# Kernel tuning notes

Measured on AMD Instinct MI355X. Metric: run time of the kernel, lower is better.

Reference implementation:

```python
"""Two layers of a hybrid chunk-causal streaming encoder, one inference step for two request groups.

Layer: x += 0.5*SwiGLU1(RMSNorm(x)); x += W_out[concat(diffattn | multiscale pool | short gated conv)](RMSNorm(x)) with one combined
input projection W_in; x += 0.5*SwiGLU2(RMSNorm(x)). Final RMSNorm.

Inputs:
  x_prompt (BATCH, SEQ, D_MODEL), positions 0..SEQ-1, no history
  x_sample (DEC_BATCH, DEC_SEQ, D_MODEL), positions PAST_LEN..PAST_LEN+DEC_SEQ-1
  cache_k, cache_v (DEPTH, DEC_BATCH, PAST_LEN, A_HEADS, 2*A_HEAD_DIM): rotated keys [k1|k2] and values
  state_pool (DEPTH, DEC_BATCH, POOL_HIST, B_WIDTH): last 15 pooling-mixer input rows
  state_conv (DEPTH, DEC_BATCH, CONV_W-1, C_WIDTH): last 2 gated conv input rows
Returns (y_prompt, y_sample, k_prompt, v_prompt, pool_prompt, conv_prompt, k_sample, v_sample, pool_sample, conv_sample):
  y_prompt (BATCH, SEQ, D_MODEL); y_sample (DEC_BATCH, DEC_SEQ, D_MODEL)
  k_prompt, v_prompt (DEPTH, BATCH, SEQ, A_HEADS, 2*A_HEAD_DIM)
  pool_prompt (DEPTH, BATCH, POOL_HIST, B_WIDTH); conv_prompt (DEPTH, BATCH, CONV_W-1, C_WIDTH)
  k_sample, v_sample (DEPTH, DEC_BATCH, DEC_SEQ, A_HEADS, 2*A_HEAD_DIM)
  pool_sample (DEPTH, DEC_BATCH, POOL_HIST, B_WIDTH); conv_sample (DEPTH, DEC_BATCH, CONV_W-1, C_WIDTH)
"""
import math
import jax, jax.numpy as jnp
from jax import lax


D_MODEL = 1024
BATCH = 8
SEQ = 2048
DEPTH = 2
DEC_BATCH = 8
DEC_SEQ = 32
PAST_LEN = 4096

CHUNK = 64
QBLK = 128
D_MIX = D_MODEL
A_WIDTH = D_MIX // 2
A_HEAD_DIM = 64
A_HEADS = A_WIDTH // (2 * A_HEAD_DIM)
A_VDIM = 2 * A_HEAD_DIM
ATTN_SCALE = A_HEAD_DIM ** -0.5
B_WIDTH = D_MIX // 4
POOL_WINDOWS = (2, 4, 8, 16)
N_POOL_GROUPS = len(POOL_WINDOWS)
POOL_GROUP = B_WIDTH // N_POOL_GROUPS
POOL_HIST = max(POOL_WINDOWS) - 1
C_WIDTH = D_MIX // 4
CONV_W = 3
D_FF = 2816
ROPE_THETA = 10000.0
EPS = 1e-6
NEG_INF = -1e30
D_IN = 3 * A_WIDTH + B_WIDTH + 3 * C_WIDTH
SPLITS = [A_WIDTH, 2 * A_WIDTH, 3 * A_WIDTH, 3 * A_WIDTH + B_WIDTH,
          3 * A_WIDTH + B_WIDTH + C_WIDTH, 3 * A_WIDTH + B_WIDTH + 2 * C_WIDTH]


F32 = jnp.float32


def rmsnorm(x, g):
    xf = x.astype(F32)
    y = xf * lax.rsqrt(jnp.mean(xf * xf, axis=-1, keepdims=True) + EPS)
    return (y * g.astype(F32)).astype(x.dtype)


def swiglu(x, wg, wu, wd):
    return (jax.nn.silu(x @ wg) * (x @ wu)) @ wd


def rope(x, pos):
    half = A_HEAD_DIM // 2
    inv = jnp.power(ROPE_THETA, -jnp.arange(half, dtype=F32) / half)
    ang = pos.astype(F32)[:, None] * inv[None, :]
    cos = jnp.cos(ang)[None, :, None, None, :]
    sin = jnp.sin(ang)[None, :, None, None, :]
    xf = x.astype(F32)
    x1, x2 = xf[..., :half], xf[..., half:]
    return jnp.concatenate([x1 * cos - x2 * sin, x2 * cos + x1 * sin], axis=-1).astype(x.dtype)


def diff_attend(q, k, v, mask, lam):
    s = jnp.einsum('bqhcd,bkhcd->bhcqk', q.astype(F32), k) * ATTN_SCALE
    if mask is not None:
        s = jnp.where(mask, s, NEG_INF)
    p = jax.nn.softmax(s, axis=-1)
    a = p[:, :, 0] - lam * p[:, :, 1]
    return jnp.einsum('bhqk,bkhe->bqhe', a, v)


def pool_mix(u_ext, pos, w_pool, scale):
    bsz, tot, _ = u_ext.shape
    t = tot - POOL_HIST
    uf = u_ext.astype(F32)
    cs = jnp.concatenate([jnp.zeros((bsz, 1, B_WIDTH), F32), jnp.cumsum(uf, axis=1)], axis=1)
    cur = uf[:, POOL_HIST:]
    outs = []
    for gi, w in enumerate(POOL_WINDOWS):
        lo, hi = gi * POOL_GROUP, (gi + 1) * POOL_GROUP
        wsum = cs[:, POOL_HIST + 1:, lo:hi] - cs[:, POOL_HIST + 1 - w:POOL_HIST + 1 - w + t, lo:hi]
        cnt = jnp.minimum(pos + 1, w).astype(F32)[None, :, None]
        outs.append(wsum / cnt - cur[..., lo:hi])
    d = jnp.stack(outs, axis=2)
    y = jnp.einsum('btgc,gce->btge', d, w_pool.astype(F32)).reshape(bsz, t, B_WIDTH)
    return (y * scale.astype(F32)).astype(u_ext.dtype)


def short_conv(v_ext, w):
    t = v_ext.shape[1] - (CONV_W - 1)
    y = w[0] * v_ext[:, 0:t]
    for j in range(1, CONV_W):
        y = y + w[j] * v_ext[:, j:j + t]
    return y


def run_trunk(x, pos, cache_k, cache_v, state_pool, state_conv, p):
    bsz, t, _ = x.shape
    new_k, new_v, new_pool, new_conv = [], [], [], []
    for l in range(DEPTH):
        h = rmsnorm(x, p['norm_ffn1'][l])
        x = x + 0.5 * swiglu(h, p['ffn1_gate'][l], p['ffn1_up'][l], p['ffn1_down'][l])
        h = rmsnorm(x, p['norm_mix'][l])
        z = h @ p['w_in'][l]
        q, k, v, u, hc, bg, cg = jnp.split(z, SPLITS, axis=-1)
        q = rope(q.reshape(bsz, t, A_HEADS, 2, A_HEAD_DIM), pos)
        k = rope(k.reshape(bsz, t, A_HEADS, 2, A_HEAD_DIM), pos)
        v = v.reshape(bsz, t, A_HEADS, A_VDIM)
        lam_init = 0.8 - 0.6 * math.exp(-0.3 * l)
        lq1, lk1 = p['lambda_q1'][l].astype(F32), p['lambda_k1'][l].astype(F32)
        lq2, lk2 = p['lambda_q2'][l].astype(F32), p['lambda_k2'][l].astype(F32)
        lam = jnp.exp(jnp.sum(lq1 * lk1)) - jnp.exp(jnp.sum(lq2 * lk2)) + lam_init
        cv = cg * hc
        if cache_k is None:
            kf, vf = k.astype(F32), v.astype(F32)
            nblk = t // QBLK
            qb = q.reshape(bsz, nblk, QBLK, A_HEADS, 2, A_HEAD_DIM).swapaxes(0, 1)
            key_chunk = jnp.arange(t) // CHUNK

            def blk(args):
                qi, bi = args
                q_chunk = (bi * QBLK + jnp.arange(QBLK)) // CHUNK
                mask = key_chunk[None, :] <= q_chunk[:, None]
                return diff_attend(qi, kf, vf, mask, lam)

            o = lax.map(blk, (qb, jnp.arange(nblk)))
            o = o.swapaxes(0, 1).reshape(bsz, t, A_HEADS, A_VDIM)
            pool_ext = jnp.concatenate([jnp.zeros((bsz, POOL_HIST, B_WIDTH), u.dtype), u], axis=1)
            conv_ext = jnp.concatenate([jnp.zeros((bsz, CONV_W - 1, C_WIDTH), cv.dtype), cv], axis=1)
        else:
            past = cache_k.shape[2]
            ck = cache_k[l].reshape(bsz, past, A_HEADS, 2, A_HEAD_DIM)
            k_all = jnp.concatenate([ck.astype(F32), k.astype(F32)], axis=1)
            v_all = jnp.concatenate([cache_v[l].astype(F32), v.astype(F32)], axis=1)
            o = diff_attend(q, k_all, v_all, None, lam)
            pool_ext = jnp.concatenate([state_pool[l].astype(u.dtype), u], axis=1)
            conv_ext = jnp.concatenate([state_conv[l].astype(cv.dtype), cv], axis=1)
        o = rmsnorm(o, p['subln'][l]) * (1.0 - lam_init)
        y_attn = o.reshape(bsz, t, A_WIDTH).astype(x.dtype)
        y_pool = pool_mix(pool_ext, pos, p['pool_w'][l], p['pool_scale'][l])
        y_conv = bg * short_conv(conv_ext, p['conv_w'][l])
        mix = jnp.concatenate([y_attn, y_pool, y_conv], axis=-1) @ p['w_out'][l]
        x = x + mix
        h = rmsnorm(x, p['norm_ffn2'][l])
        x = x + 0.5 * swiglu(h, p['ffn2_gate'][l], p['ffn2_up'][l], p['ffn2_down'][l])
        new_k.append(k.reshape(bsz, t, A_HEADS, 2 * A_HEAD_DIM))
        new_v.append(v)
        new_pool.append(pool_ext[:, -POOL_HIST:])
        new_conv.append(conv_ext[:, -(CONV_W - 1):])
    x = rmsnorm(x, p['final_norm'])
    return x, jnp.stack(new_k), jnp.stack(new_v), jnp.stack(new_pool), jnp.stack(new_conv)


def setup_inputs(seed: int = 0) -> dict:
    key = jax.random.key(seed)
    ks = jax.random.split(key, 32)

    def nrm(k, shape, s):
        return jax.random.normal(k, shape, F32) * s

    def gain(k, shape):
        return 1.0 + 0.1 * jax.random.normal(k, shape, F32)

    return {
        'x_prompt': nrm(ks[0], (BATCH, SEQ, D_MODEL), 1.0),
        'x_sample': nrm(ks[1], (DEC_BATCH, DEC_SEQ, D_MODEL), 1.0),
        'cache_k': nrm(ks[2], (DEPTH, DEC_BATCH, PAST_LEN, A_HEADS, 2 * A_HEAD_DIM), 1.0),
        'cache_v': nrm(ks[3], (DEPTH, DEC_BATCH, PAST_LEN, A_HEADS, A_VDIM), 1.0),
        'state_pool': nrm(ks[4], (DEPTH, DEC_BATCH, POOL_HIST, B_WIDTH), 1.0),
        'state_conv': nrm(ks[5], (DEPTH, DEC_BATCH, CONV_W - 1, C_WIDTH), 1.0),
        'norm_ffn1': gain(ks[6], (DEPTH, D_MODEL)),
        'ffn1_gate': nrm(ks[7], (DEPTH, D_MODEL, D_FF), D_MODEL ** -0.5),
        'ffn1_up': nrm(ks[8], (DEPTH, D_MODEL, D_FF), D_MODEL ** -0.5),
        'ffn1_down': nrm(ks[9], (DEPTH, D_FF, D_MODEL), D_FF ** -0.5),
        'norm_mix': gain(ks[10], (DEPTH, D_MODEL)),
        'w_in': nrm(ks[11], (DEPTH, D_MODEL, D_IN), D_MODEL ** -0.5),
        'lambda_q1': nrm(ks[12], (DEPTH, A_HEAD_DIM), 0.1),
        'lambda_k1': nrm(ks[13], (DEPTH, A_HEAD_DIM), 0.1),
        'lambda_q2': nrm(ks[14], (DEPTH, A_HEAD_DIM), 0.1),
        'lambda_k2': nrm(ks[15], (DEPTH, A_HEAD_DIM), 0.1),
        'subln': gain(ks[16], (DEPTH, A_VDIM)),
        'pool_w': nrm(ks[17], (DEPTH, N_POOL_GROUPS, POOL_GROUP, POOL_GROUP), POOL_GROUP ** -0.5),
        'pool_scale': gain(ks[18], (DEPTH, B_WIDTH)),
        'conv_w': nrm(ks[19], (DEPTH, CONV_W, C_WIDTH), CONV_W ** -0.5),
        'w_out': nrm(ks[20], (DEPTH, D_MIX, D_MODEL), D_MIX ** -0.5),
        'norm_ffn2': gain(ks[21], (DEPTH, D_MODEL)),
        'ffn2_gate': nrm(ks[22], (DEPTH, D_MODEL, D_FF), D_MODEL ** -0.5),
        'ffn2_up': nrm(ks[23], (DEPTH, D_MODEL, D_FF), D_MODEL ** -0.5),
        'ffn2_down': nrm(ks[24], (DEPTH, D_FF, D_MODEL), D_FF ** -0.5),
        'final_norm': gain(ks[25], (D_MODEL,)),
    }


def reference(x_prompt, x_sample, cache_k, cache_v, state_pool, state_conv,
              norm_ffn1, ffn1_gate, ffn1_up, ffn1_down, norm_mix, w_in,
              lambda_q1, lambda_k1, lambda_q2, lambda_k2, subln, pool_w, pool_scale, conv_w,
              w_out, norm_ffn2, ffn2_gate, ffn2_up, ffn2_down, final_norm):
    p = {
        'norm_ffn1': norm_ffn1, 'ffn1_gate': ffn1_gate, 'ffn1_up': ffn1_up, 'ffn1_down': ffn1_down,
        'norm_mix': norm_mix, 'w_in': w_in,
        'lambda_q1': lambda_q1, 'lambda_k1': lambda_k1, 'lambda_q2': lambda_q2, 'lambda_k2': lambda_k2,
        'subln': subln, 'pool_w': pool_w, 'pool_scale': pool_scale, 'conv_w': conv_w, 'w_out': w_out,
        'norm_ffn2': norm_ffn2, 'ffn2_gate': ffn2_gate, 'ffn2_up': ffn2_up, 'ffn2_down': ffn2_down,
        'final_norm': final_norm,
    }
    pos_prompt = jnp.arange(x_prompt.shape[1], dtype=jnp.int32)
    pos_sample = PAST_LEN + jnp.arange(x_sample.shape[1], dtype=jnp.int32)
    y_prompt, k_prompt, v_prompt, pool_prompt, conv_prompt = run_trunk(
        x_prompt, pos_prompt, None, None, None, None, p)
    y_sample, k_sample, v_sample, pool_sample, conv_sample = run_trunk(
        x_sample, pos_sample, cache_k, cache_v, state_pool, state_conv, p)
    return (y_prompt, y_sample, k_prompt, v_prompt, pool_prompt, conv_prompt,
            k_sample, v_sample, pool_sample, conv_sample)
```

## Files before the change

### kernel.hip

```cpp
#include <hip/hip_runtime.h>
#include <hip/hip_cooperative_groups.h>
#include <cstdio>
#include <cstdint>
namespace pg8 {
#define PG8_LAS __attribute__((address_space(3)))
typedef unsigned short bf16_t;
typedef short bf16x8 __attribute__((ext_vector_type(8)));
typedef float f32x4 __attribute__((ext_vector_type(4)));
typedef unsigned u32x4 __attribute__((ext_vector_type(4)));
constexpr int BM = 256, BK = 64, HALF = 128, HTB = HALF * BK * 2  , STAGE_BYTES = 8 * HTB, NXCD = 8, WGM = 8;

__host__ __device__ __forceinline__ int lds_byte(int r, int c) { const int st = (r >> 4) * 2 + (c >> 5), rr = r & 15, cc = c & 31, ob = rr * 64 + cc * 2; return st * 1024 + (ob ^ (((ob >> 9) & 1) << 5)); }
__host__ __device__ __forceinline__ void stage_rc(int b, int& R, int& C) { const int st = b / 1024, sb = b % 1024, swz = sb ^ (((sb >> 9) & 1) << 5); R = (st >> 1) * 16 + swz / 64; C = (st & 1) * 32 + (swz % 64) / 2; }
__host__ __device__ __forceinline__ int perm32(int rho) { const int n = rho >> 4, i = rho & 15; return 8 * (i >> 2) + 4 * n + (i & 3); }

struct Unit { int pm, pn; };
struct Gemm { const bf16_t* A; const bf16_t* Bt; int M, N, K; };

struct StaticOrder {
    int nM, nN, nwg, G, c;
    __host__ __device__ __forceinline__ void init(int M, int N, int G_, int c_) { nM = M / BM; nN = N / BM; nwg = nM * nN; G = G_; c = c_; }
    __host__ __device__ __forceinline__ bool next(int i, Unit& u) const {
        const long L = (long)i * G + c; if (L >= nwg) return false;
        int wgid = (int)L; { const int q = nwg / NXCD, r = nwg % NXCD, xcd = wgid % NXCD, off = wgid / NXCD; wgid = (xcd < r ? xcd * (q + 1) : r * (q + 1) + (xcd - r) * q) + off; }
// ... 583 lines not shown
__device__ __forceinline__ float* KOUT() { return *(float* const __attribute__((address_space(4)))*)(kargs() + 8 * 26); }
__device__ __forceinline__ unsigned char* KWS() { return *(unsigned char* const __attribute__((address_space(4)))*)(kargs() + 8 * 27); }

template <int MODE> __device__ __forceinline__ int wmap(int nl, int row_off) {
    if (MODE == 0) return row_off + nl;
    if (MODE == 1) return (nl >> 7) * 256 + (nl & 127) + row_off;
    const int u = nl >> 8, lc = nl & 255, hc = lc >> 6, bjx = (lc >> 5) & 1, fqx = (lc >> 3) & 3, n = (lc >> 2) & 1, j = lc & 3;
    return u * 256 + 128 * bjx + 32 * hc + 16 * n + 4 * fqx + j;
}
template <int MODE> __device__ __forceinline__ void transpose_item(const float* W, int K, int N, bf16* WT, int row_off, LAS float* scr, int item, int lane) {
    const int nblk = N / 32, kb = item / nblk, nb = item % nblk, k0 = 64 * kb, n0 = 32 * nb;
#pragma unroll 8
    for (int i = 0; i < 32; ++i) { const int kk = 2 * i + (lane >> 5); scr[kk * 33 + (lane & 31)] = __builtin_nontemporal_load(W + (size_t)(k0 + kk) * N + n0 + (lane & 31)); }
    LDS_WAIT(); asm volatile("" ::: "memory");
    const int c = lane & 7;
#pragma unroll
    for (int j = 0; j < 4; ++j) { const int n = (lane >> 3) + 8 * j; const LAS float* s = scr + (8 * c) * 33 + n;
        v4u o; o.x = pk2(s[0 * 33], s[1 * 33]); o.y = pk2(s[2 * 33], s[3 * 33]); o.z = pk2(s[4 * 33], s[5 * 33]); o.w = pk2(s[6 * 33], s[7 * 33]);
        *(v4u*)(WT + (size_t)wmap<MODE>(n0 + n, row_off) * K + k0 + 8 * c) = o; }
    LDS_WAIT(); asm volatile("" ::: "memory");
}
__device__ __forceinline__ void prologue(LAS unsigned char* lds, int gw, int NGW, int wave, int lane) {
    LAS float* scr = (LAS float*)(lds + wave * 16384);
    constexpr int I_F = 16 * 88, I_IN = 16 * 80, I_OUT = 16 * 32, I_L = 6 * I_F + I_IN + I_OUT;
    for (int it = gw; it < 2 * I_L; it += NGW) {
        const int l = it / I_L; int r = it % I_L;
        unsigned char* wl = KWS() + WS_W + (size_t)l * WL;
        if (r < I_F) { transpose_item<1>(KIN(7) + (size_t)l * D * FF, D, FF, (bf16*)(wl + W_GU1), 0, scr, r, lane); continue; } r -= I_F;
        if (r < I_F) { transpose_item<1>(KIN(8) + (size_t)l * D * FF, D, FF, (bf16*)(wl + W_GU1), 128, scr, r, lane); continue; } r -= I_F;
        if (r < I_F) { transpose_item<0>(KIN(9) + (size_t)l * D * FF, FF, D, (bf16*)(wl + W_D1), 0, scr, r, lane); continue; } r -= I_F;
        if (r < I_IN) { transpose_item<2>(KIN(11) + (size_t)l * D * DIN, D, DIN, (bf16*)(wl + W_IN), 0, scr, r, lane); continue; } r -= I_IN;
        if (r < I_OUT) { transpose_item<0>(KIN(20) + (size_t)l * D * D, D, D, (bf16*)(wl + W_OUT), 0, scr, r, lane); continue; } r -= I_OUT;
        if (r < I_F) { transpose_item<1>(KIN(22) + (size_t)l * D * FF, D, FF, (bf16*)(wl + W_GU2), 0, scr, r, lane); continue; } r -= I_F;
        if (r < I_F) { transpose_item<1>(KIN(23) + (size_t)l * D * FF, D, FF, (bf16*)(wl + W_GU2), 128, scr, r, lane); continue; } r -= I_F;
        transpose_item<0>(KIN(24) + (size_t)l * D * FF, FF, D, (bf16*)(wl + W_D2), 0, scr, r, lane);
    }
    float* rope = (float*)(KWS() + WS_ROPE);
    for (int i = gw * 64 + lane; i < 2080 * 32; i += NGW * 64) {
        const int pr = i >> 5, d = i & 31; const int pos = pr < 2048 ? pr : 4096 + (pr - 2048);
        const float inv = exp2f(-(float)d * (13.287712379549449f / 32.0f));
        const float ang = (float)pos * inv;
        const double rev = (double)ang * 0.15915494309189535; const float fr = (float)(rev - __builtin_rint(rev));
        rope[pr * 64 + d] = __builtin_amdgcn_cosf(fr); rope[pr * 64 + 32 + d] = __builtin_amdgcn_sinf(fr);
    }
    bf16* pwt_ = (bf16*)(KWS() + WS_POOLWT);
    for (int i = gw * 64 + lane; i < 2 * 4 * 64 * 64; i += NGW * 64) {
        const int c = i & 63, e = (i >> 6) & 63, lg = i >> 12;
        pwt_[i] = (bf16)(pk2(KIN(17)[(size_t)lg * 4096 + c * 64 + e], 0.f) & 0xffffu);
    }
}
template <bool FINAL> __device__ __forceinline__ void norm_rows(const float* srcP, const float* srcS, const float* g, bf16* H, float* outf, int gw, int NGW, int lane) {
    const f32x4* g4 = (const f32x4*)g + lane;
    f32x4 gv[4];
#pragma unroll
    for (int j = 0; j < 4; ++j) gv[j] = g4[64 * j];
    for (int m = gw; m < M; m += NGW) {
        const float* xr = (m < MP) ? srcP + (size_t)m * D : srcS + (size_t)(m - MP) * D;
        const f32x4* x4 = (const f32x4*)xr + lane;
        f32x4 v[4]; float s = 0.f;
#pragma unroll
        for (int j = 0; j < 4; ++j) { v[j] = x4[64 * j]; s += (v[j].x * v[j].x + v[j].y * v[j].y) + (v[j].z * v[j].z + v[j].w * v[j].w); }
        const float rstd = 1.0f / sqrtf(wave_sum(s) * (1.0f / D) + EPS);
        if (FINAL) {
            f32x4* o4 = (f32x4*)(outf + (size_t)m * D) + lane;
#pragma unroll
            for (int j = 0; j < 4; ++j) o4[64 * j] = v[j] * rstd * gv[j];
        } else {
            v2u* o2 = (v2u*)(H + (size_t)m * D) + lane;
#pragma unroll
            for (int j = 0; j < 4; ++j) { const f32x4 y = v[j] * rstd * gv[j]; v2u w; w.x = pk2(y.x, y.y); w.y = pk2(y.z, y.w); o2[64 * j] = w; }
        }
    }
}
__device__ __forceinline__ f32x16 mfma32(bf16x8 a, bf16x8 b, f32x16 c) { return __builtin_amdgcn_mfma_f32_32x32x16_bf16(a, b, c, 0, 0, 0); }


template <bool BASE16, int K> __device__ __forceinline__ void skinny_part1(LAS unsigned char* lds, const bf16* A, const bf16* Bt, const void* base, bf16* out, float scale,
                                            unsigned* slots, unsigned* cnt8, int tile, int tid) {
    const int lane = tid & 63, r32 = lane & 31, hi = lane >> 5, wid = __builtin_amdgcn_readfirstlane(tid >> 6);
    LAS float* R = (LAS float*)lds;
    LAS float* PARK = (LAS float*)(lds + 131072);
    const int rt = tile >> 5, ct = tile & 31, kw = K >> 3, k0 = wid * kw;
    const int e = tid * 2, row = e >> 5, col = e & 31;
    const size_t o = (size_t)(rt * 32 + row) * 1024 + ct * 32 + col;
    f32x2 bv; if (BASE16) { const unsigned bw = *(const unsigned*)((const bf16*)base + o); bv.x = bf2f(bw & 0xffff); bv.y = bf2f(bw >> 16); } else bv = *(const f32x2*)((const float*)base + o);
    const bf16* ap = A + (size_t)(rt * 32 + r32) * K + wid * 16 + hi * 8; const bf16* bp = Bt + (size_t)(ct * 32 + r32) * K + wid * 16 + hi * 8; (void)k0;
    f32x16 acc;
#pragma unroll
    for (int r = 0; r < 16; ++r) acc[r] = 0.f;
    constexpr int NST = K / 128, UB = (NST % 11 == 0) ? 11 : 8;
#pragma unroll 1
    for (int s0 = 0; s0 < NST; s0 += UB) { bf16x8 av[UB], bw[UB];
#pragma unroll
        for (int j = 0; j < UB; ++j) { av[j] = *(const bf16x8*)(ap + (s0 + j) * 128); bw[j] = *(const bf16x8*)(bp + (s0 + j) * 128); }
#pragma unroll
        for (int j = 0; j < UB; ++j) acc = mfma32(av[j], bw[j], acc); }
    __syncthreads();
#pragma unroll
    for (int r = 0; r < 16; ++r) R[(wid * 32 + crow(r, hi)) * 32 + r32] = acc[r];
    __syncthreads();
    f32x2 s = {0.f, 0.f};
#pragma unroll
    for (int w = 0; w < 8; ++w) s += *(const LAS f32x2*)(R + (w * 32 + row) * 32 + col);
    const f32x2 v = bv + s * scale;
    float ss = v.x * v.x + v.y * v.y; ss += swz_xor<1>(ss); ss += swz_xor<2>(ss); ss += swz_xor<4>(ss); ss += swz_xor<8>(ss);
    if ((tid & 15) == 0) __hip_atomic_store(slots + (size_t)(rt * 32 + row) * 32 + ct, __builtin_bit_cast(unsigned, ss), __ATOMIC_RELAXED, __HIP_MEMORY_SCOPE_AGENT);
    *(LAS f32x2*)(PARK + tid * 2) = v;
    asm volatile("s_waitcnt vmcnt(0)" ::: "memory");
    __syncthreads();
    if (tid == 0) __hip_atomic_fetch_add(cnt8 + 64 * rt, 1u, __ATOMIC_RELAXED, __HIP_MEMORY_SCOPE_AGENT);
    if (out) *(unsigned*)(out + o) = pk2(v.x, v.y);
    __syncthreads();
}
__device__ __forceinline__ void skinny_part2(LAS unsigned char* lds, bf16* hb, float* yout, const float* gain, unsigned* slots, unsigned* cnt8, int tile, int tid) {
    LAS float* PARK = (LAS float*)(lds + 131072);
    const int rt = tile >> 5, ct = tile & 31, e = tid * 2, row = e >> 5, col = e & 31;
    const size_t o = (size_t)(rt * 32 + row) * 1024 + ct * 32 + col;
    if (tid == 0) {
        unsigned spins = 0;
        while (__hip_atomic_load(cnt8 + 64 * rt, __ATOMIC_RELAXED, __HIP_MEMORY_SCOPE_AGENT) < 32u) { __builtin_amdgcn_s_sleep(2); if (++spins > (1u << 22)) break; }
        __builtin_amdgcn_fence(__ATOMIC_ACQUIRE, "agent");
        asm volatile("s_waitcnt vmcnt(0)" ::: "memory");
    }
    __syncthreads();
    const unsigned* sl = slots + (size_t)(rt * 32 + row) * 32 + (tid & 15) * 2;
    float tot = __builtin_bit_cast(float, __hip_atomic_load(sl, __ATOMIC_RELAXED, __HIP_MEMORY_SCOPE_AGENT)) + __builtin_bit_cast(float, __hip_atomic_load(sl + 1, __ATOMIC_RELAXED, __HIP_MEMORY_SCOPE_AGENT));
    tot += swz_xor<1>(tot); tot += swz_xor<2>(tot); tot += swz_xor<4>(tot); tot += swz_xor<8>(tot);
    const float r = 1.0f / sqrtf(tot * (1.0f / 1024.0f) + EPS);
    const f32x2 v = *(const LAS f32x2*)(PARK + tid * 2);
    const f32x2 gv = *(const f32x2*)(gain + ct * 32 + col); const f32x2 y = v * r * gv;
    if (hb) *(unsigned*)(hb + o) = pk2(y.x, y.y); else *(f32x2*)(yout + o) = y;
    __syncthreads();
}

__device__ __forceinline__ void sample_piece(LAS unsigned char* lds, int pc, int l, const bf16* Qb, const float* cache_k, const float* cache_v, const float* knew, const float* vnew, float* OPART, float* MLP, int tid) {
    const int lane = tid & 63, r32 = lane & 31, hi = lane >> 5, wid = __builtin_amdgcn_readfirstlane(tid >> 6);
    const int b = pc >> 5, h = (pc >> 3) & 3, s = pc & 7;
    const bf16* qrow = Qb + (size_t)(MP + b * 32 + r32) * 512 + h * 128 + hi * 8;
    LAS float* ML = (LAS float*)lds;
    LAS float* FAC = (LAS float*)(lds + 4096);
    LAS float* OX = (LAS float*)(lds + 8192);
    const bool extra = (s == 7) && (wid == 7);
    const size_t off = ((size_t)((l * 8 + b) * 4096 + (s * 8 + wid) * 64)) * 512 + h * 128;
    const size_t offx = ((size_t)(l * 8 + b) * 32) * 512 + h * 128;
    const float* Kt = cache_k + off; const float* Vt = cache_v + off; const float* Kx = knew + offx; const float* Vx = vnew + offx;
    float mrow[2], lrow[2]; bf16x8 pw[2][6];
#pragma unroll
    for (int c = 0; c < 2; ++c) {
        bf16x8 qf[4];
#pragma unroll
        for (int d0 = 0; d0 < 4; ++d0) qf[d0] = *(const bf16x8*)(qrow + c * 64 + d0 * 16);
        f32x16 sc[3];
        {
            LAS bf16* KS = (LAS bf16*)(lds + 8192) + wid * (64 * 72);
            f32x4 kr[16];
#pragma unroll
            for (int i = 0; i < 16; ++i) kr[i] = __builtin_nontemporal_load((const f32x4*)(Kt + (size_t)(4 * i + (lane >> 4)) * 512 + c * 64 + 4 * (lane & 15)));
#pragma unroll
            for (int i = 0; i < 16; ++i) { v2u w; w.x = pk2(kr[i].x, kr[i].y); w.y = pk2(kr[i].z, kr[i].w); *(LAS v2u*)(KS + (4 * i + (lane >> 4)) * 72 + 4 * (lane & 15)) = w; }
            LDS_WAIT();
#pragma unroll
            for (int kvb = 0; kvb < 2; ++kvb) {
                f32x16 a;
#pragma unroll
                for (int r = 0; r < 16; ++r) a[r] = 0.f;
#pragma unroll
                for (int d0 = 0; d0 < 4; ++d0) { const bf16x8 kf = *(const LAS bf16x8*)(KS + (kvb * 32 + r32) * 72 + d0 * 16 + hi * 8); a = mfma32(kf, qf[d0], a); }
                sc[kvb] = a;
            }
            LDS_WAIT();
        }
        if (extra) {
            f32x16 a;
#pragma unroll
            for (int r = 0; r < 16; ++r) a[r] = 0.f;
            const float* kp = Kx + (size_t)r32 * 512 + c * 64 + hi * 8;
#pragma unroll
            for (int d0 = 0; d0 < 4; ++d0) { const f32x4 x0 = *(const f32x4*)(kp + d0 * 16), x1 = *(const f32x4*)(kp + d0 * 16 + 4); a = mfma32(pack8(x0, x1), qf[d0], a); }
            sc[2] = a;
        } else {
#pragma unroll
            for (int r = 0; r < 16; ++r) sc[2][r] = -1e30f;
        }
        float mx = -1e30f;
#pragma unroll
        for (int r = 0; r < 16; ++r) mx = fmaxf(mx, fmaxf(fmaxf(sc[0][r], sc[1][r]), sc[2][r]));
        mx = xhalf_max(mx);
        float sum = 0.f;
#pragma unroll
        for (int kvb = 0; kvb < 3; ++kvb)
#pragma unroll
            for (int r = 0; r < 16; ++r) { const float pv = __builtin_amdgcn_exp2f(sc[kvb][r] - mx); sc[kvb][r] = pv; sum += pv; }
        sum = xhalf_sum(sum);
        mrow[c] = mx; lrow[c] = sum;
#pragma unroll
        for (int kvb = 0; kvb < 3; ++kvb)
#pragma unroll
            for (int hf = 0; hf < 2; ++hf) { v4u w; w.x = pk2(sc[kvb][8 * hf + 0], sc[kvb][8 * hf + 1]); w.y = pk2(sc[kvb][8 * hf + 2], sc[kvb][8 * hf + 3]);
                w.z = pk2(sc[kvb][8 * hf + 4], sc[kvb][8 * hf + 5]); w.w = pk2(sc[kvb][8 * hf + 6], sc[kvb][8 * hf + 7]); pw[c][2 * kvb + hf] = __builtin_bit_cast(bf16x8, w); }
    }
    asm volatile("" ::: "memory");
    f32x16 o[2][4];
#pragma unroll
    for (int c = 0; c < 2; ++c)
#pragma unroll
        for (int eb = 0; eb < 4; ++eb)
#pragma unroll
            for (int r = 0; r < 16; ++r) o[c][eb][r] = 0.f;
#pragma unroll
    for (int ks = 0; ks < 6; ++ks) {
        if (ks < 4 || extra) {
#pragma unroll
            for (int eb = 0; eb < 4; ++eb) {
                const float* vp = (ks < 4 ? Vt + (size_t)(ks * 16 + 4 * hi) * 512 : Vx + (size_t)((ks - 4) * 16 + 4 * hi) * 512) + eb * 32 + r32;
                f32x4 x0, x1;
                x0.x = __builtin_nontemporal_load(vp + 0 * 512); x0.y = __builtin_nontemporal_load(vp + 1 * 512); x0.z = __builtin_nontemporal_load(vp + 2 * 512); x0.w = __builtin_nontemporal_load(vp + 3 * 512);
                x1.x = __builtin_nontemporal_load(vp + 8 * 512); x1.y = __builtin_nontemporal_load(vp + 9 * 512); x1.z = __builtin_nontemporal_load(vp + 10 * 512); x1.w = __builtin_nontemporal_load(vp + 11 * 512);
                const bf16x8 vf = pack8(x0, x1);
                o[0][eb] = mfma32(pw[0][ks], vf, o[0][eb]); o[1][eb] = mfma32(pw[1][ks], vf, o[1][eb]);
            }
        }
    }
    if (hi == 0) {
#pragma unroll
        for (int c = 0; c < 2; ++c) { ML[((wid * 2 + c) * 32 + r32) * 2 + 0] = mrow[c]; ML[((wid * 2 + c) * 32 + r32) * 2 + 1] = lrow[c]; }
    }
    __syncthreads();
    const int pidx = s;
    if (tid < 64) {
        const int c = tid >> 5, q = tid & 31; float mw[8], lw[8]; float Mx = -1e30f;
#pragma unroll
        for (int w = 0; w < 8; ++w) { mw[w] = ML[((w * 2 + c) * 32 + q) * 2 + 0]; lw[w] = ML[((w * 2 + c) * 32 + q) * 2 + 1]; Mx = fmaxf(Mx, mw[w]); }
        float L = 0.f;
#pragma unroll
        for (int w = 0; w < 8; ++w) { const float fz = __builtin_amdgcn_exp2f(mw[w] - Mx); FAC[(w * 2 + c) * 32 + q] = fz; L += lw[w] * fz; }
        float* mp = MLP + ((size_t)((((b * 4 + h) * 2 + c) * 9 + pidx) * 32 + q)) * 2; mp[0] = Mx; mp[1] = L;
    }
    __syncthreads();
#pragma unroll
    for (int c = 0; c < 2; ++c) {
#pragma unroll
        for (int eb = 0; eb < 4; ++eb)
#pragma unroll
            for (int r = 0; r < 16; ++r) { const int q = crow(r, hi); OX[(wid * 32 + q) * 128 + eb * 32 + r32] = o[c][eb][r] * FAC[(wid * 2 + c) * 32 + q]; }
        __syncthreads();
        { const int idx = tid * 8, q = idx >> 7, e = idx & 127; f32x4 s0 = {0.f, 0.f, 0.f, 0.f}, s1 = {0.f, 0.f, 0.f, 0.f};
#pragma unroll
          for (int w = 0; w < 8; ++w) { s0 += *(const LAS f32x4*)(OX + (w * 32 + q) * 128 + e); s1 += *(const LAS f32x4*)(OX + (w * 32 + q) * 128 + e + 4); }
          float* dst = OPART + ((size_t)((((b * 4 + h) * 2 + c) * 9 + pidx) * 32 + q)) * 128 + e; *(f32x4*)dst = s0; *(f32x4*)(dst + 4) = s1; }
        __syncthreads();
    }
}

template <int W> __device__ __forceinline__ void pool_d(const LAS float* U, LAS bf16* Dd, int ch, int tbeg, int t0, bool smp) {
    float s = 0.f;
#pragma unroll
    for (int i = 0; i < W; ++i) s += U[(15 + tbeg - i) * 256 + ch];
#pragma unroll 8
    for (int k = 0; k < 32; ++k) {
        const int tt = tbeg + k; const float cur = U[(15 + tt) * 256 + ch];
        if (k > 0) s += cur - U[(15 + tt - W) * 256 + ch];
        const int pos = smp ? 4096 + tt : t0 + tt; const int cnt = (pos + 1 < W) ? pos + 1 : W;
        const float d = s * __builtin_amdgcn_rcpf((float)cnt) - cur;
        Dd[tt * 264 + ch] = (bf16)(pk2(d, 0.f) & 0xffffu);
    }
}
__device__ __forceinline__ f32x4 bf4_to_f32(v2u w) { f32x4 v; v.x = bf2f(w.x & 0xffff); v.y = bf2f(w.x >> 16); v.z = bf2f(w.y & 0xffff); v.w = bf2f(w.y >> 16); return v; }
__device__ __forceinline__ void poolconv_tile(LAS unsigned char* lds, int tl, int l, const bf16* Zb, bf16* MIX, const float* state_pool, const float* state_conv, const bf16* pwt, const float* pool_scale,
                                              const float* conv_w, float* out_cp, float* out_cs, int tid) {
    const int lane = tid & 63, r32 = lane & 31, hi = lane >> 5, wid = __builtin_amdgcn_readfirstlane(tid >> 6);
    int b, t0, TT, rowbase; bool smp;
    if (tl < 256) { b = tl >> 5; t0 = (tl & 31) * 64; TT = 64; rowbase = b * 2048 + t0; smp = false; }
    else { b = tl - 256; t0 = 0; TT = 32; rowbase = MP + b * 32; smp = true; }
    LAS float* U = (LAS float*)lds;
    LAS bf16* Dd = (LAS bf16*)(lds + 81920);
    {
        f32x4 uv[10];
#pragma unroll
        for (int k = 0; k < 10; ++k) {
            const int idx = tid + 512 * k, i = idx >> 6, c4 = (idx & 63) * 4; f32x4 v = {0.f, 0.f, 0.f, 0.f};
            if (i < 15 + TT) {
                if (i < 15 && smp) v = *(const f32x4*)(state_pool + (size_t)((l * 8 + b) * 15 + i) * 256 + c4);
                else if (i >= 15 || t0 - 15 + i >= 0) v = bf4_to_f32(*(const v2u*)(Zb + (size_t)(rowbase + i - 15) * 1024 + c4));
            }
            uv[k] = v;
        }
#pragma unroll
        for (int k = 0; k < 10; ++k) { const int idx = tid + 512 * k, i = idx >> 6, c4 = (idx & 63) * 4; if (i < 15 + TT) *(LAS f32x4*)(U + i * 256 + c4) = uv[k]; }
    }
    __syncthreads();
    {
        const int ch = tid & 255, th = tid >> 8, gi = __builtin_amdgcn_readfirstlane(ch >> 6);
        if (th * 32 < TT) {
            if (gi == 0) pool_d<2>(U, Dd, ch, th * 32, t0, smp); else if (gi == 1) pool_d<4>(U, Dd, ch, th * 32, t0, smp);
            else if (gi == 2) pool_d<8>(U, Dd, ch, th * 32, t0, smp); else pool_d<16>(U, Dd, ch, th * 32, t0, smp);
        }
    }
    __syncthreads();
    {
        const int gi = wid >> 1, th = wid & 1;
        if (th * 32 < TT) {
            f32x16 acc0, acc1;
#pragma unroll
            for (int r = 0; r < 16; ++r) { acc0[r] = 0.f; acc1[r] = 0.f; }
#pragma unroll
            for (int ks = 0; ks < 4; ++ks) {
                const bf16x8 a = *(const LAS bf16x8*)(Dd + (th * 32 + r32) * 264 + gi * 64 + ks * 16 + hi * 8);
                const bf16x8 b0 = *(const bf16x8*)(pwt + (size_t)((l * 4 + gi) * 64 + r32) * 64 + ks * 16 + hi * 8);
                const bf16x8 b1 = *(const bf16x8*)(pwt + (size_t)((l * 4 + gi) * 64 + 32 + r32) * 64 + ks * 16 + hi * 8);
                acc0 = mfma32(a, b0, acc0); acc1 = mfma32(a, b1, acc1);
            }
            const float sc0 = pool_scale[l * 256 + gi * 64 + r32], sc1 = pool_scale[l * 256 + gi * 64 + 32 + r32];
#pragma unroll
            for (int r = 0; r < 16; ++r) { const int tok = th * 32 + crow(r, hi); bf16* mp = MIX + (size_t)(rowbase + tok) * 1024 + 512 + gi * 64 + r32;
                mp[0] = (bf16)(pk2(acc0[r] * sc0, 0.f) & 0xffffu); mp[32] = (bf16)(pk2(acc1[r] * sc1, 0.f) & 0xffffu); }
        }
    }
    if (wid * 8 < TT) {
        const int cq = lane, tc = wid * 8;
        v2u hraw[10], graw[10], braw[8]; f32x4 hst[2];
        hst[0] = (f32x4){0.f, 0.f, 0.f, 0.f}; hst[1] = hst[0];
#pragma unroll
        for (int i = 0; i < 10; ++i) {
            const int ts = tc - 2 + i; hraw[i] = (v2u){0u, 0u}; graw[i] = (v2u){0u, 0u};
            if (ts >= 0 || (!smp && t0 + ts >= 0)) { const bf16* zr = Zb + (size_t)(rowbase + ts) * 1024 + 4 * cq; hraw[i] = *(const v2u*)(zr + 256); graw[i] = *(const v2u*)(zr + 768); }
        }
#pragma unroll
        for (int i = 0; i < 8; ++i) braw[i] = *(const v2u*)(Zb + (size_t)(rowbase + tc + i) * 1024 + 512 + 4 * cq);
        if (smp && tc == 0) { hst[0] = *(const f32x4*)(state_conv + (size_t)((l * 8 + b) * 2 + 0) * 256 + 4 * cq); hst[1] = *(const f32x4*)(state_conv + (size_t)((l * 8 + b) * 2 + 1) * 256 + 4 * cq); }
        const f32x4 cw0 = *(const f32x4*)(conv_w + l * 768 + 4 * cq), cw1 = *(const f32x4*)(conv_w + l * 768 + 256 + 4 * cq), cw2 = *(const f32x4*)(conv_w + l * 768 + 512 + 4 * cq);
        f32x4 cm2 = bf4_to_f32(graw[0]) * bf4_to_f32(hraw[0]), cm1 = bf4_to_f32(graw[1]) * bf4_to_f32(hraw[1]);
        if (smp && tc == 0) { cm2 = hst[0]; cm1 = hst[1]; }
#pragma unroll
        for (int i = 0; i < 8; ++i) {
            const int tt = tc + i;
            const f32x4 cv = bf4_to_f32(graw[i + 2]) * bf4_to_f32(hraw[i + 2]);
            const f32x4 y = bf4_to_f32(braw[i]) * (cw0 * cm2 + cw1 * cm1 + cw2 * cv);
            v2u w; w.x = pk2(y.x, y.y); w.y = pk2(y.z, y.w);
            *(v2u*)(MIX + (size_t)(rowbase + tt) * 1024 + 768 + 4 * cq) = w;
            if (smp) { if (tt >= 30) *(f32x4*)(out_cs + (size_t)((l * 8 + b) * 2 + tt - 30) * 256 + 4 * cq) = cv; }
            else if (t0 + tt >= 2046) *(f32x4*)(out_cp + (size_t)((l * 8 + b) * 2 + t0 + tt - 2046) * 256 + 4 * cq) = cv;
            cm2 = cm1; cm1 = cv;
        }
    }
    __syncthreads();
}

__device__ __forceinline__ void combine_phase(int l, const bf16* Ob_, const float* OPART_, const float* MLP_, bf16* MIX_, int gw, int NGW, int lane) {
    const float lam_init = (l == 0) ? 0.2f : 0.35550934f;
    float lam;
    { const float a = KIN(12)[l * 64 + lane] * KIN(13)[l * 64 + lane], c = KIN(14)[l * 64 + lane] * KIN(15)[l * 64 + lane];
      lam = __expf(wave_sum(a)) - __expf(wave_sum(c)) + lam_init; }
    const float g0 = KIN(16)[l * 128 + 2 * lane], g1 = KIN(16)[l * 128 + 2 * lane + 1];
    for (int base = gw * 8; base < MP * 4; base += NGW * 8) {
        float a0[8], a1[8];
        {
            unsigned w1[8], w2[8];
#pragma unroll
            for (int j = 0; j < 8; ++j) { const int wt = base + j, row = wt >> 2, h = wt & 3;
                w1[j] = *(const unsigned*)(Ob_ + (size_t)row * 1024 + h * 128 + 2 * lane); w2[j] = *(const unsigned*)(Ob_ + (size_t)row * 1024 + 512 + h * 128 + 2 * lane); }
#pragma unroll
            for (int j = 0; j < 8; ++j) { a0[j] = bf2f(w1[j] & 0xffff) - lam * bf2f(w2[j] & 0xffff); a1[j] = bf2f(w1[j] >> 16) - lam * bf2f(w2[j] >> 16); }
        }
        float ss[8];
#pragma unroll
        for (int j = 0; j < 8; ++j) ss[j] = a0[j] * a0[j] + a1[j] * a1[j];
#pragma unroll
        for (int j = 0; j < 8; ++j) ss[j] += swz_xor<1>(ss[j]);
#pragma unroll
        for (int j = 0; j < 8; ++j) ss[j] += swz_xor<2>(ss[j]);
// ... 294 lines not shown
```

Before: 1.763 ms.

## Stage decode V cache through swizzled LDS with transpose reads instead of scalar gathers

In the decode attention kernel, the V tile for each wave's 64 cached rows is now loaded with coalesced 16-byte vector loads, packed to bf16 and written into a swizzled LDS buffer. ds_read_b64_tr_b16 transpose reads then produce the MFMA B operand, replacing eight strided scalar global loads per fragment. The K staging loop is also split into two half-batches with a per-wave 16KB LDS slice, which lowers register pressure. The cost is extra LDS traffic, more LDS per wave and extra waits, and the correctness depends on the XOR swizzle matching the transpose-read addressing.

```diff
diff --git a/kernel.hip b/kernel.hip
--- a/kernel.hip
+++ b/kernel.hip
@@ -759,12 +759,17 @@
         for (int d0 = 0; d0 < 4; ++d0) qf[d0] = *(const bf16x8*)(qrow + c * 64 + d0 * 16);
         f32x16 sc[3];
         {
-            LAS bf16* KS = (LAS bf16*)(lds + 8192) + wid * (64 * 72);
-            f32x4 kr[16];
-#pragma unroll
-            for (int i = 0; i < 16; ++i) kr[i] = __builtin_nontemporal_load((const f32x4*)(Kt + (size_t)(4 * i + (lane >> 4)) * 512 + c * 64 + 4 * (lane & 15)));
-#pragma unroll
-            for (int i = 0; i < 16; ++i) { v2u w; w.x = pk2(kr[i].x, kr[i].y); w.y = pk2(kr[i].z, kr[i].w); *(LAS v2u*)(KS + (4 * i + (lane >> 4)) * 72 + 4 * (lane & 15)) = w; }
+            LAS bf16* KS = (LAS bf16*)(lds + 8192 + wid * 16384);
+            const float* kptr = Kt + (size_t)(lane >> 4) * 512 + c * 64 + 4 * (lane & 15);
+#pragma unroll 1
+            for (int hb = 0; hb < 2; ++hb) {
+                f32x4 kr[8];
+#pragma unroll
+                for (int i = 0; i < 8; ++i) kr[i] = __builtin_nontemporal_load((const f32x4*)(kptr + (size_t)i * 2048));
+#pragma unroll
+                for (int i = 0; i < 8; ++i) { v2u w; w.x = pk2(kr[i].x, kr[i].y); w.y = pk2(kr[i].z, kr[i].w); *(LAS v2u*)(KS + (hb * 32 + 4 * i + (lane >> 4)) * 72 + 4 * (lane & 15)) = w; }
+                kptr += 32 * 512;
+            }
             LDS_WAIT();
 #pragma unroll
             for (int kvb = 0; kvb < 2; ++kvb) {
@@ -807,6 +812,23 @@
                 w.z = pk2(sc[kvb][8 * hf + 4], sc[kvb][8 * hf + 5]); w.w = pk2(sc[kvb][8 * hf + 6], sc[kvb][8 * hf + 7]); pw[c][2 * kvb + hf] = __builtin_bit_cast(bf16x8, w); }
     }
     asm volatile("" ::: "memory");
+    LAS unsigned char* VT = lds + 8192 + wid * 16384;
+    LDS_WAIT();
+    {
+        const float* vptr = Vt + (size_t)(lane >> 5) * 512 + 4 * (lane & 31);
+#pragma unroll 1
+        for (int hb = 0; hb < 4; ++hb) {
+            f32x4 vr[8];
+#pragma unroll
+            for (int i = 0; i < 8; ++i) vr[i] = __builtin_nontemporal_load((const f32x4*)(vptr + (size_t)i * 1024));
+#pragma unroll
+            for (int i = 0; i < 8; ++i) { const unsigned row = hb * 16 + 2 * i + (lane >> 5), ch = (lane & 31) >> 1;
+                v2u w; w.x = pk2(vr[i].x, vr[i].y); w.y = pk2(vr[i].z, vr[i].w);
+                *(LAS v2u*)(VT + 256u * row + 16u * (ch ^ (((row & 3) << 2) | ((row >> 2) & 3))) + 8u * (lane & 1)) = w; }
+            vptr += 16 * 512;
+        }
+    }
+    LDS_WAIT();
     f32x16 o[2][4];
 #pragma unroll
     for (int c = 0; c < 2; ++c)
@@ -814,15 +836,35 @@
         for (int eb = 0; eb < 4; ++eb)
 #pragma unroll
             for (int r = 0; r < 16; ++r) o[c][eb][r] = 0.f;
-#pragma unroll
-    for (int ks = 0; ks < 6; ++ks) {
-        if (ks < 4 || extra) {
+    {
+        const unsigned q4 = (lane & 15) >> 2, p4 = lane & 3, l2 = 2 * ((lane >> 4) & 1) + (p4 >> 1);
+        const unsigned a0 = (unsigned)(uintptr_t)VT + 256u * (4 * hi + q4) + 8u * (p4 & 1);
+        unsigned ab[2][4];
+#pragma unroll
+        for (int t = 0; t < 2; ++t)
+#pragma unroll
+            for (int eb = 0; eb < 4; ++eb) ab[t][eb] = a0 + 2048u * t + 16u * (l2 ^ ((2 * t + hi) & 3)) + 64u * ((unsigned)eb ^ q4);
+#pragma unroll
+        for (int ks = 0; ks < 4; ++ks) {
 #pragma unroll
             for (int eb = 0; eb < 4; ++eb) {
-                const float* vp = (ks < 4 ? Vt + (size_t)(ks * 16 + 4 * hi) * 512 : Vx + (size_t)((ks - 4) * 16 + 4 * hi) * 512) + eb * 32 + r32;
+                v2u lo, hi2;
+                asm volatile("ds_read_b64_tr_b16 %0, %2 offset:%c4\n\tds_read_b64_tr_b16 %1, %3 offset:%c4\n\ts_waitcnt lgkmcnt(0)" : "=&v"(lo), "=&v"(hi2) : "v"(ab[0][eb]), "v"(ab[1][eb]), "i"(ks * 4096) : "memory");
+                v4u w; w.x = lo.x; w.y = lo.y; w.z = hi2.x; w.w = hi2.y;
+                const bf16x8 vf = __builtin_bit_cast(bf16x8, w);
+                o[0][eb] = mfma32(pw[0][ks], vf, o[0][eb]); o[1][eb] = mfma32(pw[1][ks], vf, o[1][eb]);
+            }
+        }
+    }
+    if (extra) {
+#pragma unroll
+        for (int ks = 4; ks < 6; ++ks) {
+#pragma unroll
+            for (int eb = 0; eb < 4; ++eb) {
+                const float* vp = Vx + (size_t)((ks - 4) * 16 + 4 * hi) * 512 + eb * 32 + r32;
                 f32x4 x0, x1;
-                x0.x = __builtin_nontemporal_load(vp + 0 * 512); x0.y = __builtin_nontemporal_load(vp + 1 * 512); x0.z = __builtin_nontemporal_load(vp + 2 * 512); x0.w = __builtin_nontemporal_load(vp + 3 * 512);
-                x1.x = __builtin_nontemporal_load(vp + 8 * 512); x1.y = __builtin_nontemporal_load(vp + 9 * 512); x1.z = __builtin_nontemporal_load(vp + 10 * 512); x1.w = __builtin_nontemporal_load(vp + 11 * 512);
+                x0.x = vp[0 * 512]; x0.y = vp[1 * 512]; x0.z = vp[2 * 512]; x0.w = vp[3 * 512];
+                x1.x = vp[8 * 512]; x1.y = vp[9 * 512]; x1.z = vp[10 * 512]; x1.w = vp[11 * 512];
                 const bf16x8 vf = pack8(x0, x1);
                 o[0][eb] = mfma32(pw[0][ks], vf, o[0][eb]); o[1][eb] = mfma32(pw[1][ks], vf, o[1][eb]);
             }
```

Result: no change. 1.760 ms (-0.2%).
